# Kernel optimization log

Measured on AMD Instinct MI355X. Metric: run time of the kernel, lower is better.

Reference implementation:

```python
"""Two-layer interleaved hybrid decoder trunk.

Layer 0: pre-RMSNorm -> stick-breaking attention (strictly causal, no positional
         encoding) -> residual; pre-RMSNorm -> causal depthwise-conv gated MLP -> residual.
Layer 1: pre-RMSNorm -> DSA-style sparse attention (lightning indexer, top-k key
         gather, QK-norm + rotary, causal) -> residual; pre-RMSNorm -> conv gated MLP -> residual.

Input  x: (BATCH, SEQ, D_MODEL) float32
Output  : (BATCH, SEQ, D_MODEL)
"""
import math
import jax, jax.numpy as jnp
from jax import lax

D_MODEL = 2048
BATCH = 4
SEQ = 2048
DEPTH = 2

N_MIXERS = 2
N_HEADS = 16
HEAD_DIM = D_MODEL // N_HEADS
DSA_KV_HEADS = 4
DSA_GROUP = N_HEADS // DSA_KV_HEADS
IDX_HEADS = 16
IDX_DIM = 128
TOPK_MAX = 256
Q_BLOCK = 128
D_FF = 5632
CONV_WIDTH = 3
ROPE_THETA = 10000.0
NORM_EPS = 1e-6
N_A_LAYERS = (DEPTH + 1) // 2
N_B_LAYERS = DEPTH // 2

DSA_Q_COLS = N_HEADS * HEAD_DIM
DSA_KV_COLS = DSA_KV_HEADS * HEAD_DIM
DSA_QI_COLS = IDX_HEADS * IDX_DIM
DSA_KI_COLS = IDX_DIM
DSA_WI_COLS = IDX_HEADS
DSA_IN_COLS = DSA_Q_COLS + 2 * DSA_KV_COLS + DSA_QI_COLS + DSA_KI_COLS + DSA_WI_COLS


def _rmsnorm(x, g):
    xf = x.astype(jnp.float32)
    y = xf * lax.rsqrt(jnp.mean(xf * xf, axis=-1, keepdims=True) + NORM_EPS)
    return (y * g.astype(jnp.float32)).astype(x.dtype)


def _rope_tables(seq_len, dim):
    inv_freq = 1.0 / (ROPE_THETA ** (jnp.arange(0, dim, 2, dtype=jnp.float32) / dim))
    ang = jnp.arange(seq_len, dtype=jnp.float32)[:, None] * inv_freq[None, :]
    return jnp.cos(ang), jnp.sin(ang)


def _rope(x, cos, sin):
    half = x.shape[-1] // 2
    shp = (x.shape[1],) + (1,) * (x.ndim - 3) + (half,)
    c = cos.reshape(shp).astype(x.dtype)
    s = sin.reshape(shp).astype(x.dtype)
    x1, x2 = x[..., :half], x[..., half:]
    return jnp.concatenate([x1 * c - x2 * s, x2 * c + x1 * s], axis=-1)


def _stick_breaking_attention(h, w_qkv, w_o):
    B, S, _ = h.shape
    qkv = (h @ w_qkv).reshape(B, S, 3, N_HEADS, HEAD_DIM)
    q = qkv[:, :, 0].transpose(0, 2, 1, 3)
    k = qkv[:, :, 1].transpose(0, 2, 1, 3)
    v = qkv[:, :, 2].transpose(0, 2, 1, 3)
    nb = S // Q_BLOCK
    q_blocks = q.reshape(B, N_HEADS, nb, Q_BLOCK, HEAD_DIM).transpose(2, 0, 1, 3, 4)
    s_pos = jnp.arange(S)
    scale = 1.0 / math.sqrt(HEAD_DIM)

    def one_block(args):
        qb, bi = args
        t_pos = bi * Q_BLOCK + jnp.arange(Q_BLOCK)
        z = jnp.einsum('bhtd,bhsd->bhts', qb, k).astype(jnp.float32) * scale
        mask = (s_pos[None, :] < t_pos[:, None])[None, None]
        neg_log_1m_beta = jnp.where(mask, jax.nn.softplus(z), 0.0)
        between = lax.cumsum(neg_log_1m_beta, axis=3, reverse=True) - neg_log_1m_beta
        log_a = jax.nn.log_sigmoid(z) - between
        a = jnp.where(mask, jnp.exp(log_a), 0.0)
        return jnp.einsum('bhts,bhsd->bhtd', a.astype(v.dtype), v)

    out = lax.map(one_block, (q_blocks, jnp.arange(nb)))
    out = out.transpose(1, 0, 3, 2, 4).reshape(B, S, N_HEADS * HEAD_DIM)
    return out @ w_o


def _dsa_attention(h, w_in, q_norm_g, k_norm_g, ik_norm_g, w_o):
    B, S, _ = h.shape
    proj = h @ w_in
    o0 = DSA_Q_COLS
    o1 = o0 + DSA_KV_COLS
    o2 = o1 + DSA_KV_COLS
    o3 = o2 + DSA_QI_COLS
    o4 = o3 + DSA_KI_COLS
    q = proj[..., :o0].reshape(B, S, N_HEADS, HEAD_DIM)
    k = proj[..., o0:o1].reshape(B, S, DSA_KV_HEADS, HEAD_DIM)
    v = proj[..., o1:o2].reshape(B, S, DSA_KV_HEADS, HEAD_DIM)
    qi = proj[..., o2:o3].reshape(B, S, IDX_HEADS, IDX_DIM)
    ki = proj[..., o3:o4]
    wi = proj[..., o4:]

    cos, sin = _rope_tables(S, HEAD_DIM)
    q = _rope(_rmsnorm(q, q_norm_g), cos, sin)
    k = _rope(_rmsnorm(k, k_norm_g), cos, sin)
    cos_i, sin_i = _rope_tables(S, IDX_DIM)
    qi = _rope(qi, cos_i, sin_i)
    ki = _rope(_rmsnorm(ki, ik_norm_g), cos_i, sin_i)

    topk = min(TOPK_MAX, S // 4)
    nb = S // Q_BLOCK
    q_b = q.reshape(B, nb, Q_BLOCK, N_HEADS, HEAD_DIM).swapaxes(0, 1)
    qi_b = qi.reshape(B, nb, Q_BLOCK, IDX_HEADS, IDX_DIM).swapaxes(0, 1)
    wi_b = wi.reshape(B, nb, Q_BLOCK, IDX_HEADS).swapaxes(0, 1)
    s_pos = jnp.arange(S)
    b_idx = jnp.arange(B)[:, None, None]
    idx_scale = 1.0 / math.sqrt(IDX_DIM)
    head_w_scale = 1.0 / math.sqrt(IDX_HEADS)
    attn_scale = 1.0 / math.sqrt(HEAD_DIM)

    def one_block(args):
        qb, qib, wib, bi = args
        t_pos = bi * Q_BLOCK + jnp.arange(Q_BLOCK)
        logits = jnp.einsum('bthe,bse->bths', qib, ki).astype(jnp.float32) * idx_scale
        score = jnp.einsum('bths,bth->bts', jax.nn.relu(logits),
                           wib.astype(jnp.float32)) * head_w_scale
        admissible = (s_pos[None, :] <= t_pos[:, None])[None]
        score = jnp.where(admissible, score, -jnp.inf)
        _, sel = lax.top_k(score, topk)
        k_sel = k[b_idx, sel]
        v_sel = v[b_idx, sel]
        valid = sel <= t_pos[None, :, None]
        qg = qb.reshape(B, Q_BLOCK, DSA_KV_HEADS, DSA_GROUP, HEAD_DIM)
        s = jnp.einsum('btgrd,btkgd->btgrk', qg, k_sel).astype(jnp.float32) * attn_scale
        s = jnp.where(valid[:, :, None, None, :], s, -jnp.inf)
        p = jax.nn.softmax(s, axis=-1)
        o = jnp.einsum('btgrk,btkgd->btgrd', p.astype(v.dtype), v_sel)
        return o.reshape(B, Q_BLOCK, N_HEADS * HEAD_DIM)

    out = lax.map(one_block, (q_b, qi_b, wi_b, jnp.arange(nb)))
    out = out.swapaxes(0, 1).reshape(B, S, N_HEADS * HEAD_DIM)
    return out @ w_o


def _conv_ffn(h, w_up, conv_w, conv_b, w_down):
    u = h @ w_up
    S = u.shape[1]
    up = jnp.pad(u, ((0, 0), (CONV_WIDTH - 1, 0), (0, 0)))
    c = conv_b
    for j in range(CONV_WIDTH):
        c = c + up[:, j:j + S] * conv_w[j]
    gate, val = jnp.split(c, 2, axis=-1)
    return (jax.nn.silu(gate) * val) @ w_down


def setup_inputs(seed: int = 0) -> dict:
    key = jax.random.key(seed)
    ks = jax.random.split(key, 16)
    f32 = jnp.float32

    def nrm(k, shape, fan_in):
        return jax.random.normal(k, shape, f32) * (fan_in ** -0.5)

    def gain(k, shape):
        return 1.0 + 0.02 * jax.random.normal(k, shape, f32)

    return {
        "x": jax.random.normal(ks[0], (BATCH, SEQ, D_MODEL), f32),
        "attn_norm_g": gain(ks[1], (DEPTH, D_MODEL)),
        "ffn_norm_g": gain(ks[2], (DEPTH, D_MODEL)),
        "sb_w_qkv": nrm(ks[3], (N_A_LAYERS, D_MODEL, 3 * N_HEADS * HEAD_DIM), D_MODEL),
        "sb_w_o": nrm(ks[4], (N_A_LAYERS, N_HEADS * HEAD_DIM, D_MODEL), N_HEADS * HEAD_DIM),
        "dsa_w_in": nrm(ks[5], (N_B_LAYERS, D_MODEL, DSA_IN_COLS), D_MODEL),
        "dsa_q_norm_g": gain(ks[6], (N_B_LAYERS, HEAD_DIM)),
        "dsa_k_norm_g": gain(ks[7], (N_B_LAYERS, HEAD_DIM)),
        "dsa_ik_norm_g": gain(ks[8], (N_B_LAYERS, IDX_DIM)),
        "dsa_w_o": nrm(ks[9], (N_B_LAYERS, N_HEADS * HEAD_DIM, D_MODEL), N_HEADS * HEAD_DIM),
        "ffn_w_up": nrm(ks[10], (DEPTH, D_MODEL, 2 * D_FF), D_MODEL),
        "ffn_conv_w": nrm(ks[11], (DEPTH, CONV_WIDTH, 2 * D_FF), CONV_WIDTH),
        "ffn_conv_b": 0.01 * jax.random.normal(ks[12], (DEPTH, 2 * D_FF), f32),
        "ffn_w_down": nrm(ks[13], (DEPTH, D_FF, D_MODEL), D_FF),
    }


def reference(x, attn_norm_g, ffn_norm_g, sb_w_qkv, sb_w_o, dsa_w_in, dsa_q_norm_g,
              dsa_k_norm_g, dsa_ik_norm_g, dsa_w_o, ffn_w_up, ffn_conv_w, ffn_conv_b,
              ffn_w_down):
    for i in range(DEPTH):
        h = _rmsnorm(x, attn_norm_g[i])
        j = i // N_MIXERS
        if i % N_MIXERS == 0:
            mix = _stick_breaking_attention(h, sb_w_qkv[j], sb_w_o[j])
        else:
            mix = _dsa_attention(h, dsa_w_in[j], dsa_q_norm_g[j], dsa_k_norm_g[j],
                                 dsa_ik_norm_g[j], dsa_w_o[j])
        x = x + mix
        h = _rmsnorm(x, ffn_norm_g[i])
        x = x + _conv_ffn(h, ffn_w_up[i], ffn_conv_w[i], ffn_conv_b[i], ffn_w_down[i])
    return x
```

## Files before the change

### kernel.hip

```cpp
#include <hip/hip_runtime.h>
#include <hip/hip_cooperative_groups.h>
#include <cstdio>
#include <cstdint>
namespace cg = cooperative_groups;

#ifndef HOST_REP_PHASE
#define HOST_REP_PHASE -1
#endif
#ifndef HOST_REP_EXTRA
#define HOST_REP_EXTRA 0
#endif
#ifndef MK_ONE_LAUNCH
#define MK_ONE_LAUNCH 1
#endif

#define LAS __attribute__((address_space(3)))
typedef unsigned short bf16_t;
typedef short bf16x8 __attribute__((ext_vector_type(8)));
typedef short s16x4 __attribute__((ext_vector_type(4)));
typedef float f32x4 __attribute__((ext_vector_type(4)));
typedef float f32x2 __attribute__((ext_vector_type(2)));
typedef float f32x16 __attribute__((ext_vector_type(16)));
typedef unsigned u32x4 __attribute__((ext_vector_type(4)));
typedef unsigned u32x2 __attribute__((ext_vector_type(2)));
typedef __bf16 bf16x2_t __attribute__((ext_vector_type(2)));

constexpr int BATCH = 4, SEQ = 2048, DM = 2048, NH = 16, HD = 128, MTOK = BATCH * SEQ;
constexpr int FF = 5632, NUP = 2 * FF, NQKV = 3 * DM;
constexpr int KVH = 4, NIN = 5264, NINP = 5376;
constexpr int TOPK = 256;
constexpr float NORM_EPS = 1e-6f;
constexpr float LOG2E = 1.4426950408889634f;
constexpr float QSCALE = 0.08838834764831845f * LOG2E;

constexpr size_t MiB = 1u << 20;
constexpr size_t WS_WQKV = 0, WS_WO0 = 24 * MiB, WS_WIN = 32 * MiB, WS_WO1 = 53 * MiB, WS_WUP = 61 * MiB  , WS_WDN = 149 * MiB  ;
constexpr size_t WS_GAIN = 197 * MiB + 512 * 1024  ;
constexpr size_t WS_ROPE = 193 * MiB  , WS_PART = 194 * MiB, WS_MASK = 195 * MiB, WS_WI = 197 * MiB, WS_KI = 198 * MiB;
constexpr size_t WS_XB = 200 * MiB, WS_X1 = 232 * MiB, WS_X2 = 296 * MiB;
constexpr size_t WS_SCR = 360 * MiB;
constexpr size_t WS_U = WS_SCR, WS_ACT = WS_SCR + 176 * MiB;
constexpr size_t WS_Q = WS_SCR, WS_K = WS_SCR + 32 * MiB, WS_VT = WS_SCR + 64 * MiB, WS_O = WS_SCR + 96 * MiB, WS_QI = WS_SCR + 128 * MiB, WS_KD = WS_SCR + 160 * MiB, WS_VTD = WS_SCR + 168 * MiB;
constexpr size_t WS_CTL = WS_ACT + 88 * MiB, CTL_BYTES = 65536;
constexpr size_t WS_END = WS_CTL + CTL_BYTES;

constexpr int LDS_EPI = 131072;
constexpr int LDS_MISC = LDS_EPI + 8192;
constexpr int LDS_BYTES = 147456;

__device__ __forceinline__ unsigned pk2(float lo, float hi) { f32x2 v = {lo, hi}; bf16x2_t b = __builtin_convertvector(v, bf16x2_t); return __builtin_bit_cast(unsigned, b); }
__device__ __forceinline__ bf16_t f2bf(float f) { return (bf16_t)(pk2(f, 0.f) & 0xffffu); }
__device__ __forceinline__ int crow(int r, int hi) { return (r & 3) + 8 * (r >> 2) + 4 * hi; }
__device__ __forceinline__ bf16x8 pack8(const f32x16& p, int b) {
    u32x4 w; w.x = pk2(p[b], p[b + 1]); w.y = pk2(p[b + 2], p[b + 3]); w.z = pk2(p[b + 4], p[b + 5]); w.w = pk2(p[b + 6], p[b + 7]);
    return __builtin_bit_cast(bf16x8, w);
}
__device__ __forceinline__ float swap_sum(float v) { auto rr = __builtin_amdgcn_permlane32_swap(__float_as_uint(v), __float_as_uint(v), false, false); return __uint_as_float(rr[0]) + __uint_as_float(rr[1]); }
__device__ __forceinline__ float swap_max(float v) { auto rr = __builtin_amdgcn_permlane32_swap(__float_as_uint(v), __float_as_uint(v), false, false); return fmaxf(__uint_as_float(rr[0]), __uint_as_float(rr[1])); }
__device__ __forceinline__ float wave_sum(float v) {
#pragma unroll
    for (int o = 1; o < 64; o <<= 1) v += __shfl_xor(v, o);
    return v;
}
__device__ __forceinline__ float row_rstd(const float* part, int row, int fq) {
    const f32x4* p = (const f32x4*)(part + (size_t)row * 32 + 8 * fq);
    const f32x4 a = p[0], b = p[1]; float s = ((a.x + a.y) + (a.z + a.w)) + ((b.x + b.y) + (b.z + b.w));
    s += __shfl_xor(s, 16); s += __shfl_xor(s, 32);
    return 1.0f / sqrtf(s * (1.0f / DM) + NORM_EPS);
}


#define XB_TMO      128
#define XB_XCNT(j)  (256  + 64 * (j))
#define XB_XSUB(j)  (1280 + 64 * (j))
#define XB_XGEN(j)  (2304 + 64 * (j))
#define XB_TOP      3328
#define XB_TOPGEN   3392
#define XCD_BAR_WORDS 3456
#define XB_SPIN_CAP (1u << 18)
__device__ __forceinline__ unsigned xb_ld(unsigned* p)              { return __hip_atomic_load(p, __ATOMIC_RELAXED, __HIP_MEMORY_SCOPE_AGENT); }
__device__ __forceinline__ unsigned xb_add(unsigned* p, unsigned v) { return __hip_atomic_fetch_add(p, v, __ATOMIC_RELAXED, __HIP_MEMORY_SCOPE_AGENT); }
__device__ __forceinline__ unsigned xb_xcc_id() { return (unsigned)__builtin_amdgcn_s_getreg((3 << 11) | 20) & 0xFu; }
#define XB_SPIN(cond, bar) do { unsigned _sp = 0; while (cond) { __builtin_amdgcn_s_sleep(1); \
    if ((++_sp & 255u) == 0u) { if (xb_ld(&(bar)[XB_TMO])) break; if (_sp > XB_SPIN_CAP) { atomicAdd(&(bar)[XB_TMO], 1u); break; } } } } while (0)
// ... 158 lines not shown
        for (int a = 0; a < 2; ++a)
#pragma unroll
            for (int b = 0; b < 2; ++b)
#pragma unroll
                for (int m = 0; m < 4; ++m)
#pragma unroll
                    for (int n = 0; n < 2; ++n) acc[a][b][m][n] = (f32x4){0.f, 0.f, 0.f, 0.f};
        cur = nxt; cA = nA; cB = nB; ++ui;
        if constexpr (ALIGN_EPI) { if (wr == 1) PG8_BAR; }
    }
    PG8_WAIT_V(0);
    if constexpr (!ALIGN_EPI) { if (wr == 0) PG8_BAR; }
    PG8_BAR;
#undef PG8_SA
#undef PG8_SB
#undef PG8_STAGE
#undef PG8_LDA
#undef PG8_LDB
#undef PG8_MMA
#undef PG8_WAIT_V
#undef PG8_WAIT_L
#undef PG8_BAR
#undef PG8_SCHED
}
}
using pg8::Unit;
typedef f32x4 AccT[2][2][4][2];

struct EpiQKV {
    static constexpr bool PERM = true;
    unsigned char* ws;
    __device__ __forceinline__ void operator()(const AccT& acc, const Unit& u, int wr, int wc, int fr, int fq) const {
        const int row0 = u.pm * 256 + wr * 64 + fr, kind = u.pn >> 3, colt = (u.pn & 7) * 256 + wc * 32 + 8 * fq;
        bf16_t* Vt = (bf16_t*)(ws + WS_VT);
        if (kind < 2) {
            bf16_t* base = (bf16_t*)(ws + (kind == 0 ? WS_Q : WS_K)); const float sc = kind == 0 ? QSCALE : 1.0f;
#pragma unroll
            for (int ai = 0; ai < 2; ++ai)
#pragma unroll
                for (int m = 0; m < 4; ++m) { bf16_t* rowp = base + (size_t)(row0 + ai * 128 + m * 16) * DM + colt;
#pragma unroll
                    for (int bj = 0; bj < 2; ++bj) { const f32x4 v0 = acc[ai][bj][m][0] * sc, v1 = acc[ai][bj][m][1] * sc;
                        u32x4 w; w.x = pk2(v0[0], v0[1]); w.y = pk2(v0[2], v0[3]); w.z = pk2(v1[0], v1[1]); w.w = pk2(v1[2], v1[3]);
                        *(u32x4*)(rowp + bj * 128) = w; } }
        } else {
#pragma unroll
            for (int ai = 0; ai < 2; ++ai)
#pragma unroll
                for (int m = 0; m < 4; ++m) { const int row = row0 + ai * 128 + m * 16, b = row >> 11, s = row & 2047;
#pragma unroll
                    for (int bj = 0; bj < 2; ++bj) { const int c0 = colt + bj * 128, h = c0 >> 7, d0 = c0 & 127;
                        bf16_t* p = Vt + ((size_t)(b * NH + h) * HD + d0) * SEQ + s;
#pragma unroll
                        for (int n = 0; n < 2; ++n)
#pragma unroll
                            for (int j = 0; j < 4; ++j) p[(size_t)(4 * n + j) * SEQ] = f2bf(acc[ai][bj][m][n][j]); } }
        }
    }
};
struct EpiRes {
    static constexpr bool PERM = true;
    const float* res; float* out; bf16_t* outb; float* part;
    __device__ __forceinline__ void operator()(const AccT& acc, const Unit& u, int wr, int wc, int fr, int fq) const {
        const int row0 = u.pm * 256 + wr * 64 + fr, col0 = u.pn * 256 + wc * 32 + 8 * fq;
        f32x4 rb[2][4];
#define ER_LOAD(buf, g) do { const size_t off_ = (size_t)(row0 + ((g) >> 2) * 128 + ((g) & 3) * 16) * DM + col0; \
            rb[buf][0] = *(const f32x4*)(res + off_); rb[buf][1] = *(const f32x4*)(res + off_ + 4); rb[buf][2] = *(const f32x4*)(res + off_ + 128); rb[buf][3] = *(const f32x4*)(res + off_ + 132); } while (0)
        ER_LOAD(0, 0);
#pragma unroll
        for (int g = 0; g < 8; ++g) {
            const int ai = g >> 2, m = g & 3, cur = g & 1;
            if (g + 1 < 8) ER_LOAD(cur ^ 1, g + 1);
            const int row = row0 + ai * 128 + m * 16; const size_t off = (size_t)row * DM + col0; float ss = 0.f;
#pragma unroll
            for (int bj = 0; bj < 2; ++bj) {
                const f32x4 v0 = acc[ai][bj][m][0] + rb[cur][2 * bj], v1 = acc[ai][bj][m][1] + rb[cur][2 * bj + 1];
                *(f32x4*)(out + off + bj * 128) = v0; *(f32x4*)(out + off + bj * 128 + 4) = v1;
                if (outb) { u32x4 w; w.x = pk2(v0[0], v0[1]); w.y = pk2(v0[2], v0[3]); w.z = pk2(v1[0], v1[1]); w.w = pk2(v1[2], v1[3]); *(u32x4*)(outb + off + bj * 128) = w; }
                ss += (v0[0] * v0[0] + v0[1] * v0[1]) + (v0[2] * v0[2] + v0[3] * v0[3]) + (v1[0] * v1[0] + v1[1] * v1[1]) + (v1[2] * v1[2] + v1[3] * v1[3]); }
            if (part) { ss += __shfl_xor(ss, 16); ss += __shfl_xor(ss, 32); if (fq == 0) part[(size_t)row * 32 + u.pn * 4 + wc] = ss; }
        }
#undef ER_LOAD
    }
};
struct EpiUp {
    static constexpr bool PERM = true;
    bf16_t* U; const float* part;
    __device__ __forceinline__ void operator()(const AccT& acc, const Unit& u, int wr, int wc, int fr, int fq) const {
        const int row0 = u.pm * 256 + wr * 64 + fr, col0 = u.pn * 256 + wc * 32 + 8 * fq;
// ... 349 lines not shown
        float a8[8];
#pragma unroll
        for (int e = 0; e < 8; ++e) { const float gx = cgv[0][e]; a8[e] = gx / (1.0f + __expf(-gx)) * cgv[1][e]; }
        u32x4 w; w.x = pk2(a8[0], a8[1]); w.y = pk2(a8[2], a8[3]); w.z = pk2(a8[4], a8[5]); w.w = pk2(a8[6], a8[7]);
        *(u32x4*)(ACT + (size_t)row * FF + j0) = w;
    }
}

__device__ __forceinline__ unsigned fmap(float f) { const unsigned u = __float_as_uint(f); return (u & 0x80000000u) ? ~u : (u | 0x80000000u); }
__device__ __forceinline__ void indexer_unit(const bf16_t* __restrict__ QI, const bf16_t* __restrict__ KI, const float* __restrict__ WI, unsigned* __restrict__ MASK, LAS float* sc, int b, int t0, int wave, int lane) {
    const int r = lane & 31, hh = lane >> 5, ql_r = r >> 4, head_r = r & 15;
    const int tw = t0 + 2 * wave;
    const bf16_t* ap = QI + (size_t)(b * SEQ + tw + ql_r) * DM + head_r * HD + 8 * hh;
    bf16x8 af[8];
#pragma unroll
    for (int s = 0; s < 8; ++s) af[s] = *(const bf16x8*)(ap + 16 * s);
    float wv[16];
#pragma unroll
    for (int i = 0; i < 16; ++i) { const int rw = crow(i, hh); wv[i] = WI[(size_t)(b * SEQ + tw + (rw >> 4)) * 16 + (rw & 15)]; }
    const int nkt = (t0 + 16 + 31) >> 5;
    const bf16_t* kb = KI + (size_t)(b * SEQ + r) * HD + 8 * hh;
    LAS float* myrow = sc + (2 * wave + hh) * SEQ;
    const int tq = tw + hh;
    for (int kt = 0; kt < nkt; ++kt) {
        const bf16_t* kp = kb + (size_t)kt * 32 * HD;
        bf16x8 bfr[8];
#pragma unroll
        for (int s = 0; s < 8; ++s) bfr[s] = *(const bf16x8*)(kp + 16 * s);
        f32x16 c = f32x16{};
#pragma unroll
        for (int s = 0; s < 8; ++s) c = __builtin_amdgcn_mfma_f32_32x32x16_bf16(af[s], bfr[s], c, 0, 0, 0);
        float s0 = 0.f, s1 = 0.f;
#pragma unroll
        for (int i = 0; i < 8; ++i) { s0 += wv[i] * fmaxf(c[i], 0.f); s1 += wv[i + 8] * fmaxf(c[i + 8], 0.f); }
        const float t0s = swap_sum(s0), t1s = swap_sum(s1);
        const int key = kt * 32 + r;
        float v = (hh ? t1s : t0s) + 0.0f;
        if (key > tq) v = -INFINITY;
        myrow[key] = v;
    }
    asm volatile("s_waitcnt lgkmcnt(0)" ::: "memory");
    for (int ql = 0; ql < 2; ++ql) {
        const int t = tw + ql, n = t + 1;
        unsigned* mrow = MASK + (size_t)(b * SEQ + t) * 64;
        if (n <= TOPK) {
            const int key0 = 32 * lane; unsigned w;
            if (key0 + 31 <= t) w = 0xffffffffu; else if (key0 > t) w = 0u; else w = (1u << (t - key0 + 1)) - 1u;
            mrow[lane] = w;
        } else {
            const LAS float* row = sc + (2 * wave + ql) * SEQ;
            unsigned uv[32];
#pragma unroll
            for (int e = 0; e < 32; ++e) { const int key = e * 64 + lane; uv[e] = (key < n) ? fmap(row[key]) : 0x007fffffu; }
            unsigned prefix = 0u;
            for (int bit = 31; bit >= 0; --bit) {
                const unsigned cand = prefix | (1u << bit); int cnt = 0;
#pragma unroll
                for (int e = 0; e < 32; ++e) cnt += __popcll(__ballot(uv[e] >= cand));
                if (cnt >= TOPK) prefix = cand;
            }
            int cgt = 0;
#pragma unroll
            for (int e = 0; e < 32; ++e) cgt += __popcll(__ballot(uv[e] > prefix));
            const int need = TOPK - cgt; int running = 0;
            const unsigned long long ltm = (1ull << lane) - 1ull;
            unsigned long long keep = 0ull;
#pragma unroll
// ... 69 lines not shown


constexpr int KSTR = 272, VSTR = 136, KTILE_B = 64 * KSTR, VTILE_B = 128 * VSTR, KVBUF_B = KTILE_B + VTILE_B;
struct KVStage {
    u32x4 k[2], v[2];
    __device__ __forceinline__ void load(const unsigned char* kg, size_t kstride, const unsigned char* vg, size_t vstride, int tid) {
#pragma unroll
        for (int i = 0; i < 2; ++i) { const int c = tid + 512 * i; k[i] = *(const u32x4*)(kg + (size_t)(c >> 4) * kstride + (c & 15) * 16); v[i] = *(const u32x4*)(vg + (size_t)(c >> 3) * vstride + (c & 7) * 16); }
    }
    __device__ __forceinline__ void store(LAS unsigned char* buf, int tid) const {
#pragma unroll
        for (int i = 0; i < 2; ++i) { const int c = tid + 512 * i;
            *(LAS u32x4*)(buf + (c >> 4) * KSTR + (c & 15) * 16) = k[i];
            LAS unsigned char* vp = buf + KTILE_B + (c >> 3) * VSTR + (c & 7) * 16;
            *(LAS u32x2*)vp = (u32x2){v[i].x, v[i].y}; *(LAS u32x2*)(vp + 8) = (u32x2){v[i].z, v[i].w}; }
    }
};

__device__ __forceinline__ void dsa_attn_block(const bf16_t* __restrict__ QD, const bf16_t* __restrict__ KD, const bf16_t* __restrict__ VTD, const unsigned* __restrict__ MASK, bf16_t* __restrict__ O,
                                               LAS unsigned char* lds, int b, int g, int qb64, int wave, int lane, int tid) {
    const int r = lane & 31, hh = lane >> 5, h = 4 * g + (wave & 3), q0 = 64 * qb64 + 32 * (wave >> 2);
    LAS unsigned char* qlds = lds + 2 * KVBUF_B + wave * (32 * KSTR);
    { const unsigned char* qg = (const unsigned char*)(QD + (size_t)(b * SEQ + q0) * DM + h * HD);
        u32x4 t[8];
#pragma unroll
        for (int i = 0; i < 8; ++i) { const int c = lane + 64 * i; t[i] = *(const u32x4*)(qg + (size_t)(c >> 4) * (DM * 2) + (c & 15) * 16); }
#pragma unroll
        for (int i = 0; i < 8; ++i) { const int c = lane + 64 * i; *(LAS u32x4*)(qlds + (c >> 4) * KSTR + (c & 15) * 16) = t[i]; }
        asm volatile("s_waitcnt lgkmcnt(0)" ::: "memory"); }
    const LAS unsigned char* qfp = qlds + r * KSTR + 16 * hh;
    f32x16 o[4];
#pragma unroll
    for (int d = 0; d < 4; ++d) o[d] = f32x16{};
    float mrun = -1e30f, lrun = 0.f;
    const unsigned char* kg = (const unsigned char*)(KD + (size_t)(b * SEQ) * (KVH * HD) + g * HD);
    const unsigned char* vg = (const unsigned char*)(VTD + (size_t)(b * KVH + g) * HD * SEQ);
    const unsigned long long* mrow = (const unsigned long long*)(MASK + (size_t)(b * SEQ + q0 + r) * 64);
    KVStage sA, sB;
#define MA_LOAD(ST, t) ST.load(kg + (size_t)(t) * 64 * (KVH * HD * 2), KVH * HD * 2, vg + (size_t)(t) * 64 * 2, SEQ * 2, tid)
    MA_LOAD(sA, 0);
    sA.store(lds, tid);
    asm volatile("s_waitcnt lgkmcnt(0)" ::: "memory"); __builtin_amdgcn_s_barrier(); asm volatile("" ::: "memory");
    if (qb64 >= 1) MA_LOAD(sA, 1);
    if (qb64 >= 2) MA_LOAD(sB, 2);
    unsigned long long mw_next = mrow[0];
    for (int kt = 0; kt <= qb64; ++kt) {
        LAS unsigned char* buf = lds + (kt & 1) * KVBUF_B;
        const unsigned long long mw = mw_next;
        if (kt < qb64) mw_next = mrow[kt + 1];
        const bool two = (64 * kt + 32) <= q0 + 31;
        f32x16 p0 = f32x16{}, p1 = f32x16{};
        { const LAS unsigned char* kp = buf + r * KSTR + 16 * hh;
            bf16x8 qf[8];
#pragma unroll
            for (int s = 0; s < 8; ++s) qf[s] = *(const LAS bf16x8*)(qfp + 32 * s);
#pragma unroll
            for (int s = 0; s < 8; ++s) p0 = __builtin_amdgcn_mfma_f32_32x32x16_bf16(*(const LAS bf16x8*)(kp + 32 * s), qf[s], p0, 0, 0, 0);
            if (two) {
#pragma unroll
                for (int s = 0; s < 8; ++s) p1 = __builtin_amdgcn_mfma_f32_32x32x16_bf16(*(const LAS bf16x8*)(kp + 32 * KSTR + 32 * s), qf[s], p1, 0, 0, 0); } }
        const unsigned m0 = ((unsigned)mw) >> (4 * hh), m1 = two ? (((unsigned)(mw >> 32)) >> (4 * hh)) : 0u;
        float tmax = -1e30f;
#pragma unroll
        for (int i = 0; i < 16; ++i) { const int kb = crow(i, 0); tmax = fmaxf(tmax, ((m0 >> kb) & 1u) ? p0[i] : -1e30f); tmax = fmaxf(tmax, ((m1 >> kb) & 1u) ? p1[i] : -1e30f); }
        tmax = swap_max(tmax);
        const float mnew = fmaxf(mrun, tmax);
        if (__any(mnew > mrun)) {
            const float alpha = __builtin_amdgcn_exp2f(mrun - mnew);
            lrun *= alpha;
#pragma unroll
            for (int d = 0; d < 4; ++d)
#pragma unroll
                for (int i = 0; i < 16; ++i) o[d][i] *= alpha;
        }
        float ls = 0.f;
#pragma unroll
        for (int i = 0; i < 16; ++i) { const int kb = crow(i, 0);
            const float e0 = ((m0 >> kb) & 1u) ? __builtin_amdgcn_exp2f(p0[i] - mnew) : 0.f, e1 = ((m1 >> kb) & 1u) ? __builtin_amdgcn_exp2f(p1[i] - mnew) : 0.f;
            p0[i] = e0; p1[i] = e1; ls += e0 + e1; }
        lrun += ls; mrun = mnew;
        const bf16x8 pa0 = pack8(p0, 0), pa1 = pack8(p0, 8), pa2 = pack8(p1, 0), pa3 = pack8(p1, 8);
        const LAS unsigned char* vb = buf + KTILE_B + r * VSTR + 8 * hh;
#pragma unroll
        for (int d = 0; d < 4; ++d) {
            const LAS unsigned char* vp = vb + 32 * d * VSTR;
#define VFRAG(ks) ({ const s16x4 lo_ = *(const LAS s16x4*)(vp + 32 * (ks)), hi_ = *(const LAS s16x4*)(vp + 32 * (ks) + 16); (bf16x8){lo_[0], lo_[1], lo_[2], lo_[3], hi_[0], hi_[1], hi_[2], hi_[3]}; })
            o[d] = __builtin_amdgcn_mfma_f32_32x32x16_bf16(VFRAG(0), pa0, o[d], 0, 0, 0);
            o[d] = __builtin_amdgcn_mfma_f32_32x32x16_bf16(VFRAG(1), pa1, o[d], 0, 0, 0);
            if (two) { o[d] = __builtin_amdgcn_mfma_f32_32x32x16_bf16(VFRAG(2), pa2, o[d], 0, 0, 0);
                       o[d] = __builtin_amdgcn_mfma_f32_32x32x16_bf16(VFRAG(3), pa3, o[d], 0, 0, 0); }
#undef VFRAG
        }
        if (kt & 1) { if (kt + 1 <= qb64) sB.store(lds + ((kt + 1) & 1) * KVBUF_B, tid); if (kt + 3 <= qb64) MA_LOAD(sB, kt + 3); }
        else        { if (kt + 1 <= qb64) sA.store(lds + ((kt + 1) & 1) * KVBUF_B, tid); if (kt + 3 <= qb64) MA_LOAD(sA, kt + 3); }
        asm volatile("s_waitcnt lgkmcnt(0)" ::: "memory"); __builtin_amdgcn_s_barrier(); asm volatile("" ::: "memory");
    }
#undef MA_LOAD
    asm volatile("s_waitcnt vmcnt(0)" ::: "memory");
    const float linv = 1.0f / swap_sum(lrun);
    bf16_t* op = O + (size_t)(b * SEQ + q0 + r) * DM + h * HD + 4 * hh;
#pragma unroll
    for (int d = 0; d < 4; ++d)
#pragma unroll
        for (int gq = 0; gq < 4; ++gq) { u32x2 w; w.x = pk2(o[d][4 * gq] * linv, o[d][4 * gq + 1] * linv); w.y = pk2(o[d][4 * gq + 2] * linv, o[d][4 * gq + 3] * linv); *(u32x2*)(op + 32 * d + 8 * gq) = w; }
}


__device__ __forceinline__ void sb_subtile(const LAS unsigned char* kp, const LAS unsigned char* vb, const bf16x8 (&qf)[8], const bf16x8 (&uf)[2], f32x16 (&o)[4], float& carry, bool diag, int rm) {
    f32x16 p = f32x16{};
#pragma unroll
    for (int s = 0; s < 8; ++s) p = __builtin_amdgcn_mfma_f32_32x32x16_bf16(*(const LAS bf16x8*)(kp + 32 * s), qf[s], p, 0, 0, 0);
    f32x16 sp;
#pragma unroll
    for (int i = 0; i < 16; ++i) { const float z = p[i]; float v = fmaxf(z, 0.f) + __builtin_amdgcn_logf(1.0f + __builtin_amdgcn_exp2f(-fabsf(z)));
        if (diag && crow(i, 0) >= rm) v = 0.f; sp[i] = v; }
    f32x16 c;
#pragma unroll
    for (int i = 0; i < 16; ++i) c[i] = carry;
    c = __builtin_amdgcn_mfma_f32_32x32x16_bf16(uf[0], pack8(sp, 0), c, 0, 0, 0);
    c = __builtin_amdgcn_mfma_f32_32x32x16_bf16(uf[1], pack8(sp, 8), c, 0, 0, 0);
#pragma unroll
    for (int i = 0; i < 16; ++i) { float v = __builtin_amdgcn_exp2f(p[i] - c[i]); if (diag && crow(i, 0) >= rm) v = 0.f; p[i] = v; }
    carry = swap_max(c[0]);
    const bf16x8 pa0 = pack8(p, 0), pa1 = pack8(p, 8);
#pragma unroll
    for (int d = 0; d < 4; ++d) { const LAS unsigned char* vp = vb + 32 * d * VSTR;
        const s16x4 l0 = *(const LAS s16x4*)vp, h0 = *(const LAS s16x4*)(vp + 16), l1 = *(const LAS s16x4*)(vp + 32), h1 = *(const LAS s16x4*)(vp + 48);
        o[d] = __builtin_amdgcn_mfma_f32_32x32x16_bf16((bf16x8){l0[0], l0[1], l0[2], l0[3], h0[0], h0[1], h0[2], h0[3]}, pa0, o[d], 0, 0, 0);
        o[d] = __builtin_amdgcn_mfma_f32_32x32x16_bf16((bf16x8){l1[0], l1[1], l1[2], l1[3], h1[0], h1[1], h1[2], h1[3]}, pa1, o[d], 0, 0, 0); }
}
__device__ __forceinline__ void sb_attn_block(const bf16_t* __restrict__ Q, const bf16_t* __restrict__ K, const bf16_t* __restrict__ Vt, bf16_t* __restrict__ O, LAS unsigned char* lds,
                                              int bh, int qblk, int wave, int lane, int tid) {
    const int r = lane & 31, hh = lane >> 5, b = bh >> 4, h = bh & 15, q0 = qblk * 256 + wave * 32, rm = r - 4 * hh;
    bf16x8 uf[2];
#pragma unroll
    for (int s2 = 0; s2 < 2; ++s2) { u32x4 w; unsigned e[8];
#pragma unroll
        for (int j = 0; j < 8; ++j) { const int key = 16 * s2 + 8 * (j >> 2) + 4 * hh + (j & 3); e[j] = (key >= r) ? 0x3f80u : 0u; }
        w.x = e[0] | (e[1] << 16); w.y = e[2] | (e[3] << 16); w.z = e[4] | (e[5] << 16); w.w = e[6] | (e[7] << 16); uf[s2] = __builtin_bit_cast(bf16x8, w); }
    const bf16_t* qp = Q + (size_t)(b * SEQ + q0 + r) * DM + h * HD + 8 * hh;
    bf16x8 qf[8];
#pragma unroll
    for (int s = 0; s < 8; ++s) qf[s] = *(const bf16x8*)(qp + 16 * s);
    f32x16 o[4];
#pragma unroll
    for (int d = 0; d < 4; ++d) o[d] = f32x16{};
    float carry = 0.f; bool done = false;
    const unsigned char* kg = (const unsigned char*)(K + (size_t)(b * SEQ) * DM + h * HD);
    const unsigned char* vg = (const unsigned char*)(Vt + (size_t)bh * HD * SEQ);
    volatile LAS unsigned* flags = (volatile LAS unsigned*)(lds + 2 * KVBUF_B);
    const int ktop = qblk * 4 + 3;
    KVStage sA, sB;
#define SB_LOAD(ST, t) ST.load(kg + (size_t)(t) * 64 * (DM * 2), DM * 2, vg + (size_t)(t) * 64 * 2, SEQ * 2, tid)
    SB_LOAD(sA, ktop);
    sA.store(lds, tid);
// ... 94 lines not shown
    }
};
constexpr int KIBUF_B = 128 * KSTR;
__device__ __forceinline__ void indexer_block(const bf16_t* __restrict__ QI, const bf16_t* __restrict__ KI, const float* __restrict__ WI, unsigned* __restrict__ MASK, float* __restrict__ SC,
                                              LAS unsigned char* lds, int b, int qb16, int wave, int lane, int tid) {
    const int r = lane & 31, hh = lane >> 5, t0 = 16 * qb16, tw = t0 + 2 * wave;
    const bf16_t* ap = QI + (size_t)(b * SEQ + tw + (r >> 4)) * DM + (r & 15) * HD + 8 * hh;
    bf16x8 af[8];
#pragma unroll
    for (int s = 0; s < 8; ++s) af[s] = *(const bf16x8*)(ap + 16 * s);
    float wv[16];
#pragma unroll
    for (int i = 0; i < 16; ++i) { const int rw = crow(i, hh); wv[i] = WI[(size_t)(b * SEQ + tw + (rw >> 4)) * 16 + (rw & 15)]; }
    float* myrow = SC + ((size_t)(b * 128 + qb16) * 16 + 2 * wave + hh) * SEQ;
    const int tq = tw + hh, ntile = (t0 + 16 + 127) >> 7;
    const unsigned char* kg = (const unsigned char*)(KI + (size_t)(b * SEQ) * HD);
    KiStage sA, sB;
    sA.load(kg, tid);
    sA.store(lds, tid);
    asm volatile("s_waitcnt lgkmcnt(0)" ::: "memory"); __builtin_amdgcn_s_barrier(); asm volatile("" ::: "memory");
    if (ntile > 1) sA.load(kg + (size_t)1 * 128 * (HD * 2), tid);
    if (ntile > 2) sB.load(kg + (size_t)2 * 128 * (HD * 2), tid);
    for (int kt = 0; kt < ntile; ++kt) {
        const LAS unsigned char* buf = lds + (kt & 1) * KIBUF_B;
#pragma unroll
        for (int j = 0; j < 4; ++j) { const int key0 = 128 * kt + 32 * j;
            if (key0 <= t0 + 15) {
                const LAS unsigned char* kp = buf + (32 * j + r) * KSTR + 16 * hh;
                f32x16 c = f32x16{};
#pragma unroll
                for (int s = 0; s < 8; ++s) c = __builtin_amdgcn_mfma_f32_32x32x16_bf16(af[s], *(const LAS bf16x8*)(kp + 32 * s), c, 0, 0, 0);
                float s0 = 0.f, s1 = 0.f;
#pragma unroll
                for (int i = 0; i < 8; ++i) { s0 += wv[i] * fmaxf(c[i], 0.f); s1 += wv[i + 8] * fmaxf(c[i + 8], 0.f); }
                const float t0s = swap_sum(s0), t1s = swap_sum(s1);
                const int key = key0 + r;
                float v = (hh ? t1s : t0s) + 0.0f;
                if (key > tq) v = -INFINITY;
                myrow[key] = v; } }
        if (kt & 1) { if (kt + 1 < ntile) sB.store(lds + ((kt + 1) & 1) * KIBUF_B, tid); if (kt + 3 < ntile) sB.load(kg + (size_t)(kt + 3) * 128 * (HD * 2), tid); }
        else        { if (kt + 1 < ntile) sA.store(lds + ((kt + 1) & 1) * KIBUF_B, tid); if (kt + 3 < ntile) sA.load(kg + (size_t)(kt + 3) * 128 * (HD * 2), tid); }
        asm volatile("s_waitcnt lgkmcnt(0)" ::: "memory"); __builtin_amdgcn_s_barrier(); asm volatile("" ::: "memory");
    }
    asm volatile("s_waitcnt vmcnt(0)" ::: "memory");
    { const float* rowa = SC + ((size_t)(b * 128 + qb16) * 16 + 2 * wave) * SEQ;
      unsigned* mrowa = MASK + (size_t)(b * SEQ + tw) * 64;
      select_two(rowa, rowa + SEQ, tw, mrowa, mrowa + 64, lane); }
}

constexpr int N_PHASES = 12;
__global__ void __launch_bounds__(512, 2) fwd_kernel(Args a) {
    extern __shared__ __attribute__((aligned(16))) unsigned char lds_raw[];
    LAS unsigned char* lds = (LAS unsigned char*)lds_raw;
    cg::grid_group grid = cg::this_grid();
    const int tid = threadIdx.x, lane = tid & 63, wave = __builtin_amdgcn_readfirstlane(tid >> 6);
    const int G = gridDim.x, bx = blockIdx.x;
    const int gw = bx * 8 + wave, ngw = G * 8;
    unsigned char* ws = a.ws;
    const int lo = a.ph_lo, hi = a.ph_hi;
#ifndef REP_PHASE
#define REP_PHASE -1
#endif
#ifndef REP_COUNT
#define REP_COUNT 1
#endif
#define IN(k) (lo <= (k) && (k) < hi)
#define GSYNC(k) do { if ((k) == 0 && a.ph_hi > 1000) grid.sync(); xcd_barrier(xbar); } while (0)
#define SEAM(k) do { if (IN(k) && IN((k) + 1)) GSYNC(k); } while (0)
#define REPS(k) for (int rep_ = 0; rep_ < ((k) == REP_PHASE ? REP_COUNT : 1); ++rep_, (void)(((k) == REP_PHASE && rep_ < REP_COUNT) ? (xcd_barrier(xbar), 0) : 0))
    bf16_t* XB = (bf16_t*)(ws + WS_XB); float* X1 = (float*)(ws + WS_X1); float* X2 = (float*)(ws + WS_X2); float* PART = (float*)(ws + WS_PART);
    bf16_t* Qb = (bf16_t*)(ws + WS_Q); bf16_t* Kb = (bf16_t*)(ws + WS_K); bf16_t* Vtb = (bf16_t*)(ws + WS_VT); bf16_t* Ob = (bf16_t*)(ws + WS_O);
    bf16_t* QIb = (bf16_t*)(ws + WS_QI); bf16_t* KDb = (bf16_t*)(ws + WS_KD); bf16_t* VTDb = (bf16_t*)(ws + WS_VTD); bf16_t* KIb = (bf16_t*)(ws + WS_KI);
    float* WIb = (float*)(ws + WS_WI); unsigned* MASKb = (unsigned*)(ws + WS_MASK);
    bf16_t* ACTb = (bf16_t*)(ws + WS_ACT);
    const float* ropeC = (const float*)(ws + WS_ROPE); const float* ropeS = ropeC + SEQ * 64;

    if (tid < 16) ((volatile LAS unsigned*)(lds + LDS_MISC))[tid] = 0u;
    __syncthreads();
    XcdBarrier xbar = xcd_barrier_post((unsigned*)(ws + WS_CTL), (volatile LAS unsigned*)(lds + LDS_MISC) + 8);
    const Offload offl = make_offload(G);
    if (IN(0)) REPS(0) { prologue_phase(a, lds, gw, ngw, wave, lane, offl); }
    SEAM(0);
    if (IN(1)) REPS(1) {
        pg8::Gemm g{XB, (const bf16_t*)(ws + WS_WQKV), MTOK, NQKV, DM}; pg8::StaticOrder S; S.init(MTOK, NQKV, G, bx);
        EpiQKV E{ws};
        pg8::gemm_phase<EpiQKV, pg8::StaticOrder, true, true>(lds, g, S, E);
    }
    SEAM(1);
    if (IN(2)) REPS(2) { for (int unit = bx; unit < BATCH * NH * 8; unit += G) sb_attn_block(Qb, Kb, Vtb, Ob, lds, unit >> 3, 7 - (unit & 7), wave, lane, tid); }
    SEAM(2);
    if (IN(3)) REPS(3) {
        pg8::Gemm g{Ob, (const bf16_t*)(ws + WS_WO0), MTOK, DM, DM}; pg8::StaticOrder S; S.init(MTOK, DM, G, bx);
        EpiRes E{a.x, X1, XB, PART};
        pg8::gemm_phase<EpiRes, pg8::StaticOrder, true, true>(lds, g, S, E);
    }
    SEAM(3);
    if (IN(4)) REPS(4) {
        const int Gg = offl.up0 ? offl.g_up : G;
        if (bx < Gg) {
        pg8::Gemm g{XB, (const bf16_t*)(ws + WS_WUP), MTOK, NUP, DM, 254, -2}; pg8::StaticOrder S; S.init_tiles(33, NUP / 256, Gg, bx);
        EpiUpConv E{ACTb, PART, a.conv_w, a.conv_b, (LAS float*)(lds + LDS_EPI)};
        pg8::gemm_phase<EpiUpConv, pg8::StaticOrder, true, true>(lds, g, S, E);
        } else { LAS float* scr = (LAS float*)(lds + wave * 16640); const int vw = (bx - Gg) * 8 + wave, nvw = (G - Gg) * 8;
            convert_items(a, scr, WI5, WI6, vw, nvw, lane); convert_items(a, scr, WI1, WI2, vw, nvw, lane); }
    }
    SEAM(4);
    if (IN(5)) REPS(5) {
        pg8::Gemm g{ACTb, (const bf16_t*)(ws + WS_WDN), MTOK, DM, FF}; pg8::StaticOrder S; S.init(MTOK, DM, G, bx);
        EpiRes E{X1, X2, XB, PART};
        pg8::gemm_phase<EpiRes, pg8::StaticOrder, true, true>(lds, g, S, E);
    }
    SEAM(5);
    if (IN(6)) REPS(6) {
        const int Gg = offl.in1 ? offl.g_in : G;
        if (bx < Gg) {
        pg8::Gemm g{XB, (const bf16_t*)(ws + WS_WIN), MTOK, NINP, DM}; pg8::StaticOrder S; S.init(MTOK, NINP, Gg, bx);
        EpiDsaIn E{ws, (LAS float*)(lds + LDS_EPI)};
        pg8::gemm_phase<EpiDsaIn, pg8::StaticOrder, true, true>(lds, g, S, E);
        } else { LAS float* scr = (LAS float*)(lds + wave * 16640); const int vw = (bx - Gg) * 8 + wave, nvw = (G - Gg) * 8;
            convert_items(a, scr, WI2, WI3, vw, nvw, lane); convert_items(a, scr, WI4, WI5, vw, nvw, lane); }
    }
    SEAM(6);
// ... 71 lines not shown
```

Measured before the change: 1.966 ms.

## Rewrite stick-breaking attention as per-wave units with fragment-native K/V layouts

The QKV epilogue now writes K and V directly in MFMA fragment order, so each wave can load its K/V operands from global memory with one coalesced bf16x8 load per lane. A new wave-granular stick-breaking attention loop replaces the LDS-staged block version, with each wave owning a 32-row query tile, prefetching the next K tile and exiting early once the carry saturates. The softplus and masking are simplified by clamping, and diagonal masking is applied only on the diagonal tile. Smaller tweaks change DSA masking to bit-select with a large negative sentinel instead of branches, and compute ReLU with integer ops. This gives up LDS reuse of K/V across waves in exchange for no block barriers and finer load balancing.

```diff
diff --git a/kernel.hip b/kernel.hip
--- a/kernel.hip
+++ b/kernel.hip
@@ -50,6 +50,7 @@
 
 __device__ __forceinline__ unsigned pk2(float lo, float hi) { f32x2 v = {lo, hi}; bf16x2_t b = __builtin_convertvector(v, bf16x2_t); return __builtin_bit_cast(unsigned, b); }
 __device__ __forceinline__ bf16_t f2bf(float f) { return (bf16_t)(pk2(f, 0.f) & 0xffffu); }
+__device__ __forceinline__ float relu_i(float x) { const int b = __float_as_int(x); return __int_as_float(b > 0 ? b : 0); }
 __device__ __forceinline__ int crow(int r, int hi) { return (r & 3) + 8 * (r >> 2) + 4 * hi; }
 __device__ __forceinline__ bf16x8 pack8(const f32x16& p, int b) {
     u32x4 w; w.x = pk2(p[b], p[b + 1]); w.y = pk2(p[b + 2], p[b + 3]); w.z = pk2(p[b + 4], p[b + 5]); w.w = pk2(p[b + 6], p[b + 7]);
@@ -274,29 +275,42 @@
     unsigned char* ws;
     __device__ __forceinline__ void operator()(const AccT& acc, const Unit& u, int wr, int wc, int fr, int fq) const {
         const int row0 = u.pm * 256 + wr * 64 + fr, kind = u.pn >> 3, colt = (u.pn & 7) * 256 + wc * 32 + 8 * fq;
-        bf16_t* Vt = (bf16_t*)(ws + WS_VT);
-        if (kind < 2) {
-            bf16_t* base = (bf16_t*)(ws + (kind == 0 ? WS_Q : WS_K)); const float sc = kind == 0 ? QSCALE : 1.0f;
+        if (kind == 0) {
+            bf16_t* base = (bf16_t*)(ws + WS_Q);
 #pragma unroll
             for (int ai = 0; ai < 2; ++ai)
 #pragma unroll
                 for (int m = 0; m < 4; ++m) { bf16_t* rowp = base + (size_t)(row0 + ai * 128 + m * 16) * DM + colt;
 #pragma unroll
-                    for (int bj = 0; bj < 2; ++bj) { const f32x4 v0 = acc[ai][bj][m][0] * sc, v1 = acc[ai][bj][m][1] * sc;
+                    for (int bj = 0; bj < 2; ++bj) { const f32x4 v0 = acc[ai][bj][m][0] * QSCALE, v1 = acc[ai][bj][m][1] * QSCALE;
                         u32x4 w; w.x = pk2(v0[0], v0[1]); w.y = pk2(v0[2], v0[3]); w.z = pk2(v1[0], v1[1]); w.w = pk2(v1[2], v1[3]);
                         *(u32x4*)(rowp + bj * 128) = w; } }
+        } else if (kind == 1) {
+            bf16_t* KF = (bf16_t*)(ws + WS_K);
+#pragma unroll
+            for (int ai = 0; ai < 2; ++ai)
+#pragma unroll
+                for (int m = 0; m < 4; ++m) { const int row = row0 + ai * 128 + m * 16, b = row >> 11, st = row & 2047;
+#pragma unroll
+                    for (int bj = 0; bj < 2; ++bj) { const int c0 = colt + bj * 128, h = c0 >> 7, d0 = c0 & 127;
+                        const size_t idx = ((((size_t)(b * NH + h) * 64 + (st >> 5)) * 8 + (d0 >> 4)) * 64 + (st & 31) + 32 * ((d0 >> 3) & 1)) * 8;
+                        const f32x4 v0 = acc[ai][bj][m][0], v1 = acc[ai][bj][m][1];
+                        u32x4 w; w.x = pk2(v0[0], v0[1]); w.y = pk2(v0[2], v0[3]); w.z = pk2(v1[0], v1[1]); w.w = pk2(v1[2], v1[3]);
+                        *(u32x4*)(KF + idx) = w; } }
         } else {
+            bf16_t* VF = (bf16_t*)(ws + WS_VT);
 #pragma unroll
             for (int ai = 0; ai < 2; ++ai)
 #pragma unroll
-                for (int m = 0; m < 4; ++m) { const int row = row0 + ai * 128 + m * 16, b = row >> 11, s = row & 2047;
+                for (int m = 0; m < 4; ++m) { const int row = row0 + ai * 128 + m * 16, b = row >> 11, st = row & 2047, k32 = st & 31, kk = k32 & 15;
+                    const int slot = 4 * (kk >> 3) + (kk & 3), lhi = 32 * ((kk >> 2) & 1), s2 = k32 >> 4;
 #pragma unroll
                     for (int bj = 0; bj < 2; ++bj) { const int c0 = colt + bj * 128, h = c0 >> 7, d0 = c0 & 127;
-                        bf16_t* p = Vt + ((size_t)(b * NH + h) * HD + d0) * SEQ + s;
+                        bf16_t* p = VF + (((((size_t)(b * NH + h) * 64 + (st >> 5)) * 4 + (d0 >> 5)) * 2 + s2) * 64 + (d0 & 31) + lhi) * 8 + slot;
 #pragma unroll
                         for (int n = 0; n < 2; ++n)
 #pragma unroll
-                            for (int j = 0; j < 4; ++j) p[(size_t)(4 * n + j) * SEQ] = f2bf(acc[ai][bj][m][n][j]); } }
+                            for (int j = 0; j < 4; ++j) p[(4 * n + j) * 8] = f2bf(acc[ai][bj][m][n][j]); } }
         }
     }
 };
@@ -712,7 +726,7 @@
         for (int s = 0; s < 8; ++s) c = __builtin_amdgcn_mfma_f32_32x32x16_bf16(af[s], bfr[s], c, 0, 0, 0);
         float s0 = 0.f, s1 = 0.f;
 #pragma unroll
-        for (int i = 0; i < 8; ++i) { s0 += wv[i] * fmaxf(c[i], 0.f); s1 += wv[i + 8] * fmaxf(c[i + 8], 0.f); }
+        for (int i = 0; i < 8; ++i) { s0 += wv[i] * relu_i(c[i]); s1 += wv[i + 8] * relu_i(c[i + 8]); }
         const float t0s = swap_sum(s0), t1s = swap_sum(s1);
         const int key = kt * 32 + r;
         float v = (hh ? t1s : t0s) + 0.0f;
@@ -848,7 +862,7 @@
     f32x16 o[4];
 #pragma unroll
     for (int d = 0; d < 4; ++d) o[d] = f32x16{};
-    float mrun = -1e30f, lrun = 0.f;
+    float mrun = -1e29f, lrun = 0.f;
     const unsigned char* kg = (const unsigned char*)(KD + (size_t)(b * SEQ) * (KVH * HD) + g * HD);
     const unsigned char* vg = (const unsigned char*)(VTD + (size_t)(b * KVH + g) * HD * SEQ);
     const unsigned long long* mrow = (const unsigned long long*)(MASK + (size_t)(b * SEQ + q0 + r) * 64);
@@ -875,10 +889,15 @@
             if (two) {
 #pragma unroll
                 for (int s = 0; s < 8; ++s) p1 = __builtin_amdgcn_mfma_f32_32x32x16_bf16(*(const LAS bf16x8*)(kp + 32 * KSTR + 32 * s), qf[s], p1, 0, 0, 0); } }
-        const unsigned m0 = ((unsigned)mw) >> (4 * hh), m1 = two ? (((unsigned)(mw >> 32)) >> (4 * hh)) : 0u;
-        float tmax = -1e30f;
-#pragma unroll
-        for (int i = 0; i < 16; ++i) { const int kb = crow(i, 0); tmax = fmaxf(tmax, ((m0 >> kb) & 1u) ? p0[i] : -1e30f); tmax = fmaxf(tmax, ((m1 >> kb) & 1u) ? p1[i] : -1e30f); }
+        const int m0 = (int)(((unsigned)mw) >> (4 * hh)), m1 = two ? (int)(((unsigned)(mw >> 32)) >> (4 * hh)) : 0;
+        const unsigned NEGB = 0xf149f2cau;
+#pragma unroll
+        for (int i = 0; i < 16; ++i) { const int kb = crow(i, 0);
+            const unsigned t0 = (unsigned)((m0 << (31 - kb)) >> 31), t1 = (unsigned)((m1 << (31 - kb)) >> 31);
+            p0[i] = __uint_as_float((__float_as_uint(p0[i]) & t0) | (NEGB & ~t0)); p1[i] = __uint_as_float((__float_as_uint(p1[i]) & t1) | (NEGB & ~t1)); }
+        float tmax = fmaxf(p0[0], p1[0]);
+#pragma unroll
+        for (int i = 1; i < 16; ++i) tmax = fmaxf(fmaxf(tmax, p0[i]), p1[i]);
         tmax = swap_max(tmax);
         const float mnew = fmaxf(mrun, tmax);
         if (__any(mnew > mrun)) {
@@ -891,9 +910,7 @@
         }
         float ls = 0.f;
 #pragma unroll
-        for (int i = 0; i < 16; ++i) { const int kb = crow(i, 0);
-            const float e0 = ((m0 >> kb) & 1u) ? __builtin_amdgcn_exp2f(p0[i] - mnew) : 0.f, e1 = ((m1 >> kb) & 1u) ? __builtin_amdgcn_exp2f(p1[i] - mnew) : 0.f;
-            p0[i] = e0; p1[i] = e1; ls += e0 + e1; }
+        for (int i = 0; i < 16; ++i) { const float e0 = __builtin_amdgcn_exp2f(p0[i] - mnew), e1 = __builtin_amdgcn_exp2f(p1[i] - mnew); p0[i] = e0; p1[i] = e1; ls += e0 + e1; }
         lrun += ls; mrun = mnew;
         const bf16x8 pa0 = pack8(p0, 0), pa1 = pack8(p0, 8), pa2 = pack8(p1, 0), pa3 = pack8(p1, 8);
         const LAS unsigned char* vb = buf + KTILE_B + r * VSTR + 8 * hh;
@@ -928,15 +945,17 @@
     for (int s = 0; s < 8; ++s) p = __builtin_amdgcn_mfma_f32_32x32x16_bf16(*(const LAS bf16x8*)(kp + 32 * s), qf[s], p, 0, 0, 0);
     f32x16 sp;
 #pragma unroll
-    for (int i = 0; i < 16; ++i) { const float z = p[i]; float v = fmaxf(z, 0.f) + __builtin_amdgcn_logf(1.0f + __builtin_amdgcn_exp2f(-fabsf(z)));
-        if (diag && crow(i, 0) >= rm) v = 0.f; sp[i] = v; }
+    for (int i = 0; i < 16; ++i) sp[i] = __builtin_amdgcn_logf(1.0f + __builtin_amdgcn_exp2f(fminf(p[i], 120.0f)));
+    if (diag) {
+#pragma unroll
+        for (int i = 0; i < 16; ++i) if (crow(i, 0) >= rm) { sp[i] = 0.f; p[i] = -1e30f; } }
     f32x16 c;
 #pragma unroll
     for (int i = 0; i < 16; ++i) c[i] = carry;
     c = __builtin_amdgcn_mfma_f32_32x32x16_bf16(uf[0], pack8(sp, 0), c, 0, 0, 0);
     c = __builtin_amdgcn_mfma_f32_32x32x16_bf16(uf[1], pack8(sp, 8), c, 0, 0, 0);
 #pragma unroll
-    for (int i = 0; i < 16; ++i) { float v = __builtin_amdgcn_exp2f(p[i] - c[i]); if (diag && crow(i, 0) >= rm) v = 0.f; p[i] = v; }
+    for (int i = 0; i < 16; ++i) p[i] = __builtin_amdgcn_exp2f(p[i] - c[i]);
     carry = swap_max(c[0]);
     const bf16x8 pa0 = pack8(p, 0), pa1 = pack8(p, 8);
 #pragma unroll
@@ -1097,7 +1116,7 @@
                 for (int s = 0; s < 8; ++s) c = __builtin_amdgcn_mfma_f32_32x32x16_bf16(af[s], *(const LAS bf16x8*)(kp + 32 * s), c, 0, 0, 0);
                 float s0 = 0.f, s1 = 0.f;
 #pragma unroll
-                for (int i = 0; i < 8; ++i) { s0 += wv[i] * fmaxf(c[i], 0.f); s1 += wv[i + 8] * fmaxf(c[i + 8], 0.f); }
+                for (int i = 0; i < 8; ++i) { s0 += wv[i] * relu_i(c[i]); s1 += wv[i + 8] * relu_i(c[i + 8]); }
                 const float t0s = swap_sum(s0), t1s = swap_sum(s1);
                 const int key = key0 + r;
                 float v = (hh ? t1s : t0s) + 0.0f;
@@ -1111,6 +1130,69 @@
     { const float* rowa = SC + ((size_t)(b * 128 + qb16) * 16 + 2 * wave) * SEQ;
       unsigned* mrowa = MASK + (size_t)(b * SEQ + tw) * 64;
       select_two(rowa, rowa + SEQ, tw, mrowa, mrowa + 64, lane); }
+}
+
+
+__device__ __forceinline__ void sb_attn_waves(const bf16_t* __restrict__ Q, const bf16_t* __restrict__ KF, const bf16_t* __restrict__ VF, bf16_t* __restrict__ O, int gw, int ngw, int lane) {
+    const int r = lane & 31, hh = lane >> 5, rm = r - 4 * hh;
+    bf16x8 uf[2];
+#pragma unroll
+    for (int s2 = 0; s2 < 2; ++s2) { u32x4 w; unsigned e[8];
+#pragma unroll
+        for (int j = 0; j < 8; ++j) { const int key = 16 * s2 + 8 * (j >> 2) + 4 * hh + (j & 3); e[j] = (key >= r) ? 0x3f80u : 0u; }
+        w.x = e[0] | (e[1] << 16); w.y = e[2] | (e[3] << 16); w.z = e[4] | (e[5] << 16); w.w = e[6] | (e[7] << 16); uf[s2] = __builtin_bit_cast(bf16x8, w); }
+    for (int unit = gw; unit < BATCH * NH * 64; unit += ngw) {
+        const int bh = unit >> 6, qt = 63 - (unit & 63), b = bh >> 4, h = bh & 15, q0 = qt * 32;
+        const bf16_t* qp = Q + (size_t)(b * SEQ + q0 + r) * DM + h * HD + 8 * hh;
+        bf16x8 qf[8];
+#pragma unroll
+        for (int s = 0; s < 8; ++s) qf[s] = *(const bf16x8*)(qp + 16 * s);
+        f32x16 o[4];
+#pragma unroll
+        for (int d = 0; d < 4; ++d) o[d] = f32x16{};
+        float carry = 0.f;
+        const bf16x8* kbase = (const bf16x8*)KF + (size_t)bh * 64 * 8 * 64 + lane;
+        const bf16x8* vbase = (const bf16x8*)VF + (size_t)bh * 64 * 8 * 64 + lane;
+        bf16x8 kf[8];
+#pragma unroll
+        for (int s = 0; s < 8; ++s) kf[s] = kbase[(size_t)(qt * 8 + s) * 64];
+        for (int kt = qt; kt >= 0; --kt) {
+            bf16x8 vf[8], kn[8];
+#pragma unroll
+            for (int i = 0; i < 8; ++i) vf[i] = vbase[(size_t)(kt * 8 + i) * 64];
+            const int ktn = kt > 0 ? kt - 1 : 0;
+#pragma unroll
+            for (int s = 0; s < 8; ++s) kn[s] = kbase[(size_t)(ktn * 8 + s) * 64];
+            f32x16 p = f32x16{};
+#pragma unroll
+            for (int s = 0; s < 8; ++s) p = __builtin_amdgcn_mfma_f32_32x32x16_bf16(kf[s], qf[s], p, 0, 0, 0);
+            f32x16 sp;
+#pragma unroll
+            for (int i = 0; i < 16; ++i) sp[i] = __builtin_amdgcn_logf(1.0f + __builtin_amdgcn_exp2f(fminf(p[i], 120.0f)));
+            if (kt == qt) {
+#pragma unroll
+                for (int i = 0; i < 16; ++i) if (crow(i, 0) >= rm) { sp[i] = 0.f; p[i] = -1e30f; } }
+            f32x16 c;
+#pragma unroll
+            for (int i = 0; i < 16; ++i) c[i] = carry;
+            c = __builtin_amdgcn_mfma_f32_32x32x16_bf16(uf[0], pack8(sp, 0), c, 0, 0, 0);
+            c = __builtin_amdgcn_mfma_f32_32x32x16_bf16(uf[1], pack8(sp, 8), c, 0, 0, 0);
+#pragma unroll
+            for (int i = 0; i < 16; ++i) p[i] = __builtin_amdgcn_exp2f(p[i] - c[i]);
+            carry = swap_max(c[0]);
+            const bf16x8 pa0 = pack8(p, 0), pa1 = pack8(p, 8);
+#pragma unroll
+            for (int d = 0; d < 4; ++d) { o[d] = __builtin_amdgcn_mfma_f32_32x32x16_bf16(vf[2 * d], pa0, o[d], 0, 0, 0); o[d] = __builtin_amdgcn_mfma_f32_32x32x16_bf16(vf[2 * d + 1], pa1, o[d], 0, 0, 0); }
+            if (__all(carry > SB_EXIT)) break;
+#pragma unroll
+            for (int s = 0; s < 8; ++s) kf[s] = kn[s];
+        }
+        bf16_t* op = O + (size_t)(b * SEQ + q0 + r) * DM + h * HD + 4 * hh;
+#pragma unroll
+        for (int d = 0; d < 4; ++d)
+#pragma unroll
+            for (int g = 0; g < 4; ++g) { u32x2 w; w.x = pk2(o[d][4 * g], o[d][4 * g + 1]); w.y = pk2(o[d][4 * g + 2], o[d][4 * g + 3]); *(u32x2*)(op + 32 * d + 8 * g) = w; }
+    }
 }
 
 constexpr int N_PHASES = 12;
@@ -1152,7 +1234,7 @@
         pg8::gemm_phase<EpiQKV, pg8::StaticOrder, true, true>(lds, g, S, E);
     }
     SEAM(1);
-    if (IN(2)) REPS(2) { for (int unit = bx; unit < BATCH * NH * 8; unit += G) sb_attn_block(Qb, Kb, Vtb, Ob, lds, unit >> 3, 7 - (unit & 7), wave, lane, tid); }
+    if (IN(2)) REPS(2) { sb_attn_waves(Qb, Kb, Vtb, Ob, gw, ngw, lane); }
     SEAM(2);
     if (IN(3)) REPS(3) {
         pg8::Gemm g{Ob, (const bf16_t*)(ws + WS_WO0), MTOK, DM, DM}; pg8::StaticOrder S; S.init(MTOK, DM, G, bx);
```

Result: no change. 1.959 ms (-0.4%).
